# Performance work log

Measured on AMD Instinct MI355X. Metric: run time of the kernel, lower is better.

The kernel has to match this reference:

```python
"""Hybrid streaming-encoder trunk: DEPTH layers, each with macaron SwiGLU FFN halves, parallel head-group token mixing (RG-LRU | differential attention | forgetting attention) and memory cross-attention, all wrapped in sandwich RMSNorm.

Inputs:  x (BATCH, SEQ, D_MODEL), mem (BATCH, N_MEM, D_MODEL), plus per-layer stacked weights.
Output:  (BATCH, SEQ, D_MODEL).
All mixers are chunk-causal with CHUNK = 64; forgetting attention is frame-causal.
"""
import math
import jax, jax.numpy as jnp
from jax import lax
import numpy as np

D_MODEL = 2048
BATCH = 4
SEQ = 4096
DEPTH = 4

CHUNK = 64
Q_BLOCK = 128
N_MEM = 256
D_MIX = D_MODEL
LRU_WIDTH = D_MIX // 2
LRU_BLOCKS = 8
LRU_BLOCK_W = LRU_WIDTH // LRU_BLOCKS
CONV_W = 4
RGLRU_C = 8.0
DIFF_HEADS = 4
DIFF_DH = D_MIX // 4 // (2 * DIFF_HEADS)
DIFF_VD = 2 * DIFF_DH
FOX_HEADS = 4
FOX_DH = D_MIX // 4 // FOX_HEADS
XATTN_HEADS = 4
XATTN_DH = D_MODEL // XATTN_HEADS
D_FF = ((8 * D_MODEL // 3 + 255) // 256) * 256
FFN_RESIDUAL_WEIGHT = 0.5
REL_BUCKETS = 32
REL_MAX_DIST = 128
NORM_EPS = 1e-6
NEG_INF = -1e30
N_NORMS = 8

IN_SIZES = (
    LRU_WIDTH, LRU_WIDTH,
    DIFF_HEADS * 2 * DIFF_DH, DIFF_HEADS * 2 * DIFF_DH, DIFF_HEADS * DIFF_VD,
    FOX_HEADS * FOX_DH, FOX_HEADS * FOX_DH, FOX_HEADS * FOX_DH,
    FOX_HEADS,
)
D_IN = sum(IN_SIZES)
IN_SPLITS = tuple(int(v) for v in np.cumsum(IN_SIZES)[:-1])
D_CAT = LRU_WIDTH + DIFF_HEADS * DIFF_VD + FOX_HEADS * FOX_DH


def rms_norm(x, g):
    x32 = x.astype(jnp.float32)
    return x32 * lax.rsqrt(jnp.mean(x32 * x32, axis=-1, keepdims=True) + NORM_EPS) * g


def swiglu(h, w_in, w_out):
    gate, up = jnp.split(h @ w_in, 2, axis=-1)
    return (jax.nn.silu(gate) * up) @ w_out


def causal_conv(x, w, b):
    S = x.shape[1]
    xp = jnp.pad(x, ((0, 0), (CONV_W - 1, 0), (0, 0)))
    return b + sum(xp[:, k:k + S] * w[k] for k in range(CONV_W))


def _linear_recurrence_combine(c1, c2):
    a1, b1 = c1
    a2, b2 = c2
    return a1 * a2, a2 * b1 + b2


def rg_lru(x, gate_w, gate_b, lam):
    B, S, W = x.shape
    xb = x.reshape(B, S, LRU_BLOCKS, LRU_BLOCK_W)
    gates = jnp.einsum('bsnd,gnde->gbsne', xb, gate_w).reshape(2, B, S, W) + gate_b[:, None, None, :]
    r = jax.nn.sigmoid(gates[0])
    i = jax.nn.sigmoid(gates[1])
    log_a = -RGLRU_C * r * jax.nn.softplus(-lam)
    a = jnp.exp(log_a)
    b = jnp.sqrt(-jnp.expm1(2.0 * log_a)) * (i * x)
    _, hs = lax.associative_scan(_linear_recurrence_combine, (a, b), axis=1)
    return hs


def t5_bucket(rel):
    nb = REL_BUCKETS // 2
    max_exact = nb // 2
    n = jnp.abs(rel)
    large = max_exact + (jnp.log(jnp.maximum(n, max_exact).astype(jnp.float32) / max_exact)
                         / math.log(REL_MAX_DIST / max_exact) * (nb - max_exact)).astype(jnp.int32)
    large = jnp.minimum(large, nb - 1)
    return jnp.where(rel > 0, nb, 0) + jnp.where(n < max_exact, n, large)


def diff_attention(q, k, v, lam, rel_bias):
    B, S = q.shape[:2]
    scale = DIFF_DH ** -0.5
    kpos = jnp.arange(S)

    def block(i):
        start = i * Q_BLOCK
        qb = lax.dynamic_slice_in_dim(q, start, Q_BLOCK, axis=1)
        qpos = start + jnp.arange(Q_BLOCK)
        bias = rel_bias[t5_bucket(kpos[None, :] - qpos[:, None])].transpose(2, 0, 1)
        allowed = (kpos[None, :] // CHUNK) <= (qpos[:, None] // CHUNK)
        logits = jnp.einsum('bqhcd,bkhcd->bchqk', qb, k) * scale + bias[None, None]
        p = jax.nn.softmax(jnp.where(allowed, logits, NEG_INF), axis=-1)
        attn = p[:, 0] - lam * p[:, 1]
        return jnp.einsum('bhqk,bkhe->bqhe', attn, v)

    out = lax.map(block, jnp.arange(S // Q_BLOCK))
    return out.transpose(1, 0, 2, 3, 4).reshape(B, S, DIFF_HEADS, DIFF_VD)


def forgetting_attention(q, k, v, log_f):
    B, S = q.shape[:2]
    scale = FOX_DH ** -0.5
    cum = jnp.cumsum(log_f, axis=1).transpose(0, 2, 1)
    kpos = jnp.arange(S)

    def block(i):
        start = i * Q_BLOCK
        qb = lax.dynamic_slice_in_dim(q, start, Q_BLOCK, axis=1)
        cq = lax.dynamic_slice_in_dim(cum, start, Q_BLOCK, axis=2)
        qpos = start + jnp.arange(Q_BLOCK)
        allowed = kpos[None, :] <= qpos[:, None]
        logits = jnp.einsum('bqhd,bkhd->bhqk', qb, k) * scale + cq[..., :, None] - cum[..., None, :]
        p = jax.nn.softmax(jnp.where(allowed, logits, NEG_INF), axis=-1)
        return jnp.einsum('bhqk,bkhd->bqhd', p, v)

    out = lax.map(block, jnp.arange(S // Q_BLOCK))
    return out.transpose(1, 0, 2, 3, 4).reshape(B, S, FOX_HEADS, FOX_DH)


def token_mixer(h, w_in, conv_w, conv_b, gate_w, gate_b, lru_lambda, diff_lambda, subln_g,
                f_bias, rel_bias, w_out, lam_init):
    B, S, _ = h.shape
    a_x, a_y, dq, dk, dv, fq, fk, fv, fl = jnp.split(h @ w_in, IN_SPLITS, axis=-1)
    a_out = rg_lru(causal_conv(a_x, conv_w, conv_b), gate_w, gate_b, lru_lambda) * jax.nn.gelu(a_y)
    lam = (jnp.exp(jnp.sum(diff_lambda[0] * diff_lambda[1]))
           - jnp.exp(jnp.sum(diff_lambda[2] * diff_lambda[3])) + lam_init)
    d_out = diff_attention(dq.reshape(B, S, DIFF_HEADS, 2, DIFF_DH),
                           dk.reshape(B, S, DIFF_HEADS, 2, DIFF_DH),
                           dv.reshape(B, S, DIFF_HEADS, DIFF_VD), lam, rel_bias)
    d_out = rms_norm(d_out, subln_g) * (1.0 - lam_init)
    log_f = jax.nn.log_sigmoid(fl + f_bias)
    f_out = forgetting_attention(fq.reshape(B, S, FOX_HEADS, FOX_DH), fk.reshape(B, S, FOX_HEADS, FOX_DH),
                                 fv.reshape(B, S, FOX_HEADS, FOX_DH), log_f)
    cat = jnp.concatenate([a_out, d_out.reshape(B, S, -1), f_out.reshape(B, S, -1)], axis=-1)
    return cat @ w_out


def memory_cross_attention(h, mem, w_q, w_kv, w_o):
    B, S, _ = h.shape
    M = mem.shape[1]
    q = (h @ w_q).reshape(B, S, XATTN_HEADS, XATTN_DH)
    k, v = jnp.split(mem @ w_kv, 2, axis=-1)
    k = k.reshape(B, M, XATTN_HEADS, XATTN_DH)
    v = v.reshape(B, M, XATTN_HEADS, XATTN_DH)
    p = jax.nn.softmax(jnp.einsum('bqhd,bkhd->bhqk', q, k) * XATTN_DH ** -0.5, axis=-1)
    return jnp.einsum('bhqk,bkhd->bqhd', p, v).reshape(B, S, D_MODEL) @ w_o


def setup_inputs(seed: int = 0) -> dict:
    key = jax.random.key(seed)
    ks = jax.random.split(key, 22)
    nrm = jax.random.normal
    f32 = jnp.float32
    u = jax.random.uniform(ks[10], (DEPTH, LRU_WIDTH), f32, 0.9, 0.999)
    p = u ** (1.0 / RGLRU_C)
    return {
        "x": nrm(ks[0], (BATCH, SEQ, D_MODEL), f32),
        "mem": nrm(ks[1], (BATCH, N_MEM, D_MODEL), f32),
        "norm_g": 1.0 + 0.05 * nrm(ks[2], (DEPTH, N_NORMS, D_MODEL), f32),
        "ffn1_w_in": nrm(ks[3], (DEPTH, D_MODEL, 2 * D_FF), f32) * D_MODEL ** -0.5,
        "ffn1_w_out": nrm(ks[4], (DEPTH, D_FF, D_MODEL), f32) * D_FF ** -0.5,
        "w_in": nrm(ks[5], (DEPTH, D_MODEL, D_IN), f32) * D_MODEL ** -0.5,
        "conv_w": nrm(ks[6], (DEPTH, CONV_W, LRU_WIDTH), f32) * CONV_W ** -0.5,
        "conv_b": 0.01 * nrm(ks[7], (DEPTH, LRU_WIDTH), f32),
        "lru_gate_w": nrm(ks[8], (DEPTH, 2, LRU_BLOCKS, LRU_BLOCK_W, LRU_BLOCK_W), f32) * LRU_BLOCK_W ** -0.5,
        "lru_gate_b": 0.01 * nrm(ks[9], (DEPTH, 2, LRU_WIDTH), f32),
        "lru_lambda": jnp.log(p) - jnp.log1p(-p),
        "diff_lambda": 0.1 * nrm(ks[11], (DEPTH, 4, DIFF_DH), f32),
        "diff_subln_g": 1.0 + 0.05 * nrm(ks[12], (DEPTH, DIFF_VD), f32),
        "fox_f_bias": jax.random.uniform(ks[13], (DEPTH, FOX_HEADS), f32, 1.0, 5.0),
        "rel_bias": 0.5 * nrm(ks[14], (REL_BUCKETS, DIFF_HEADS), f32),
        "w_out": nrm(ks[15], (DEPTH, D_CAT, D_MODEL), f32) * D_CAT ** -0.5,
        "xattn_w_q": nrm(ks[16], (DEPTH, D_MODEL, D_MODEL), f32) * D_MODEL ** -0.5,
        "xattn_w_kv": nrm(ks[17], (DEPTH, D_MODEL, 2 * D_MODEL), f32) * D_MODEL ** -0.5,
        "xattn_w_o": nrm(ks[18], (DEPTH, D_MODEL, D_MODEL), f32) * D_MODEL ** -0.5,
        "ffn2_w_in": nrm(ks[19], (DEPTH, D_MODEL, 2 * D_FF), f32) * D_MODEL ** -0.5,
        "ffn2_w_out": nrm(ks[20], (DEPTH, D_FF, D_MODEL), f32) * D_FF ** -0.5,
    }


def reference(x, mem, norm_g, ffn1_w_in, ffn1_w_out, w_in, conv_w, conv_b, lru_gate_w, lru_gate_b,
              lru_lambda, diff_lambda, diff_subln_g, fox_f_bias, rel_bias, w_out, xattn_w_q,
              xattn_w_kv, xattn_w_o, ffn2_w_in, ffn2_w_out):
    out_dtype = x.dtype
    h = x.astype(jnp.float32)
    mem32 = mem.astype(jnp.float32)
    for l in range(DEPTH):
        g = norm_g[l]
        lam_init = 0.8 - 0.6 * math.exp(-0.3 * l)
        h = h + FFN_RESIDUAL_WEIGHT * rms_norm(swiglu(rms_norm(h, g[0]), ffn1_w_in[l], ffn1_w_out[l]), g[1])
        mix = token_mixer(rms_norm(h, g[2]), w_in[l], conv_w[l], conv_b[l], lru_gate_w[l], lru_gate_b[l],
                          lru_lambda[l], diff_lambda[l], diff_subln_g[l], fox_f_bias[l], rel_bias,
                          w_out[l], lam_init)
        h = h + rms_norm(mix, g[3])
        h = h + rms_norm(memory_cross_attention(rms_norm(h, g[4]), mem32, xattn_w_q[l], xattn_w_kv[l],
                                                xattn_w_o[l]), g[5])
        h = h + FFN_RESIDUAL_WEIGHT * rms_norm(swiglu(rms_norm(h, g[6]), ffn2_w_in[l], ffn2_w_out[l]), g[7])
    return h.astype(out_dtype)
```

## Files before the change

kernel.hip:

```cpp
#include <hip/hip_runtime.h>
#include <cstdio>
#include <cstdint>

#ifndef PROBE_DUP
#define PROBE_DUP 0u
#endif
#ifndef MK_ONE_LAUNCH
#define MK_ONE_LAUNCH 1
#endif

#define LAS __attribute__((address_space(3)))
#define GAS __attribute__((address_space(1)))
typedef unsigned short bf16;
typedef short bf16x8 __attribute__((ext_vector_type(8)));
typedef short s16x4 __attribute__((ext_vector_type(4)));
typedef float f32x2 __attribute__((ext_vector_type(2)));
typedef float f32x4 __attribute__((ext_vector_type(4)));
typedef float f32x16 __attribute__((ext_vector_type(16)));
typedef unsigned u32x2 __attribute__((ext_vector_type(2)));
typedef unsigned u32x4 __attribute__((ext_vector_type(4)));
typedef GAS unsigned gu32;

constexpr int BATCH = 4, SEQ = 4096, M = BATCH * SEQ, DM = 2048, DEPTH = 4, DFF = 5632, DIN = 5124, DINP = 5120, NMEM = 256, MROWS = BATCH * NMEM;
constexpr int LRUW = 1024;
// ... 30 lines not shown
__device__ __forceinline__ float fast_exp(float x) { return __builtin_amdgcn_exp2f(x * 1.4426950408889634f); }
__device__ __forceinline__ int crow(int r, int hi) { return (r & 3) + 8 * (r >> 2) + 4 * hi; }
#define LDS_WAIT() asm volatile("s_waitcnt lgkmcnt(0)" ::: "memory")
#define VM_WAIT() asm volatile("s_waitcnt vmcnt(0)" ::: "memory")

namespace pg8 {
constexpr int BM = 256, BK = 64, HALF = 128, HTB = HALF * BK * 2, STAGE_BYTES = 8 * HTB, NXCD = 8, WGM = 4;
__host__ __device__ __forceinline__ int lds_byte(int r, int c) { return (r >> 3) * 1024 + (r & 7) * 128 + ((((c >> 3) ^ (r >> 1)) & 7) * 16) + (c & 7) * 2; }
__host__ __device__ __forceinline__ void stage_rc(int b, int& R, int& C) { const int piece = b / 1024, sb = b % 1024, rr = sb / 128, pos = (sb % 128) / 16; R = piece * 8 + rr; C = ((pos ^ (R >> 1)) & 7) * 8; }
__host__ __device__ __forceinline__ int perm32(int rho) { const int n = rho >> 4, i = rho & 15; return 8 * (i >> 2) + 4 * n + (i & 3); }

struct Unit { int pm, pn; const char* a; const char* b; size_t ooff; };
struct Gemm { int lda, ldb, K; };

struct Ord {
    const char* A; const char* B; size_t a_tile, b_tile, b_batch; int nM, nN, G, c, ldc, ocols;
    __device__ __forceinline__ bool next(int i, Unit& u) const {
        const int nwg = nM * nN; const long L = (long)i * G + c; if (L >= nwg) return false;
        int wgid = (int)L; { const int q = nwg / NXCD, r = nwg % NXCD, xcd = wgid % NXCD, off = wgid / NXCD; wgid = (xcd < r ? xcd * (q + 1) : r * (q + 1) + (xcd - r) * q) + off; }
        const int nig = WGM * nN, gid = wgid / nig, fm = gid * WGM, gsz = (nM - fm) < WGM ? (nM - fm) : WGM;
        u.pm = fm + ((wgid % nig) % gsz); u.pn = (wgid % nig) / gsz;
        u.a = A + (size_t)u.pm * a_tile; u.b = B + (size_t)u.pn * b_tile + (size_t)(u.pm >> 4) * b_batch;
        u.ooff = (size_t)u.pm * 256 * ldc + (size_t)u.pn * ocols; return true;
    }
};
struct OrdG {
    const char* KV; const char* WQ; int G, c;
    __device__ __forceinline__ bool next(int i, Unit& u) const {
        const long L = (long)i * G + c; if (L >= 512) return false;
        const int z = (int)L >> 3, pn = (int)L & 7, l = z >> 4, b = (z >> 2) & 3, h = z & 3;
        u.pm = 0; u.pn = pn;
        u.a = KV + ((size_t)(b * 256) * 16384 + l * 4096 + h * 512) * 2;
        u.b = WQ + ((size_t)l * DM * DM + (size_t)(pn * 256) * DM + h * 512) * 2;
        u.ooff = ((size_t)(l * 4 + b) * 1024 + h * 256) * DM + pn * 256; return true;
    }
};
struct OrdU {
    const char* KV; const char* WOT; int G, c;
    __device__ __forceinline__ bool next(int i, Unit& u) const {
        const long L = (long)i * G + c; if (L >= 512) return false;
        const int z = (int)L >> 3, pm = (int)L & 7, l = z >> 4, b = (z >> 2) & 3, h = z & 3;
        u.pm = pm; u.pn = 0;
        u.a = WOT + ((size_t)l * DM * DM + (size_t)(pm * 256) * DM + h * 512) * 2;
        u.b = KV + ((size_t)(b * 256) * 16384 + l * 4096 + 2048 + h * 512) * 2;
        u.ooff = ((size_t)(l * 4 + b) * DM + pm * 256) * 1024 + h * 256; return true;
    }
};

struct EpiBf16 {
    static constexpr bool PERM = true, AFTER_DRAIN = false;
    bf16* O; int ldc; float scale; const float* rs;
    __device__ __forceinline__ void operator()(const f32x4 (&acc)[2][2][4][2], const Unit& u, int wr, int wc, int fr, int fq) const {
        bf16* base = O + u.ooff + (size_t)(wr * 64 + fr) * ldc + wc * 32 + 8 * fq;
        const float* rsp = rs ? rs + u.pm * BM + wr * 64 + fr : nullptr;
        float scv[2][4];
#pragma unroll
        for (int ai = 0; ai < 2; ++ai)
#pragma unroll
            for (int m = 0; m < 4; ++m) scv[ai][m] = rsp ? scale * rsp[ai * HALF + m * 16] : scale;
#pragma unroll
        for (int ai = 0; ai < 2; ++ai)
#pragma unroll
            for (int m = 0; m < 4; ++m) { bf16* rowp = base + (size_t)(ai * HALF + m * 16) * ldc; const float sc = scv[ai][m];
#pragma unroll
                for (int bj = 0; bj < 2; ++bj) { const f32x4 v0 = acc[ai][bj][m][0] * sc, v1 = acc[ai][bj][m][1] * sc;
                    u32x4 w; w.x = cvt_pk_bf16(v0[0], v0[1]); w.y = cvt_pk_bf16(v0[2], v0[3]); w.z = cvt_pk_bf16(v1[0], v1[1]); w.w = cvt_pk_bf16(v1[2], v1[3]);
                    *(u32x4*)(rowp + bj * HALF) = w; } }
    }
};
struct EpiSwiGLU {
    static constexpr bool PERM = true, AFTER_DRAIN = false;
    bf16* O; int ldc; const float* rs;
    __device__ __forceinline__ void operator()(const f32x4 (&acc)[2][2][4][2], const Unit& u, int wr, int wc, int fr, int fq) const {
        bf16* base = O + u.ooff + (size_t)(wr * 64 + fr) * ldc + wc * 32 + 8 * fq;
        const float* rsp = rs + u.pm * BM + wr * 64 + fr;
        float scv[2][4];
#pragma unroll
        for (int ai = 0; ai < 2; ++ai)
#pragma unroll
            for (int m = 0; m < 4; ++m) scv[ai][m] = rsp[ai * HALF + m * 16];
#pragma unroll
        for (int ai = 0; ai < 2; ++ai)
#pragma unroll
            for (int m = 0; m < 4; ++m) { bf16* rowp = base + (size_t)(ai * HALF + m * 16) * ldc; float o[8]; const float sc = scv[ai][m];
#pragma unroll
                for (int n = 0; n < 2; ++n)
#pragma unroll
                    for (int e = 0; e < 4; ++e) { const float g = acc[ai][0][m][n][e] * sc, up = acc[ai][1][m][n][e] * sc; o[n * 4 + e] = g * sigmoidf_(g) * up; }
                u32x4 w; w.x = cvt_pk_bf16(o[0], o[1]); w.y = cvt_pk_bf16(o[2], o[3]); w.z = cvt_pk_bf16(o[4], o[5]); w.w = cvt_pk_bf16(o[6], o[7]);
                *(u32x4*)rowp = w; }
    }
};
struct EpiF32 {
    static constexpr bool PERM = false, AFTER_DRAIN = false;
    float* C; int ldc;
    __device__ __forceinline__ void operator()(const f32x4 (&acc)[2][2][4][2], const Unit& u, int wr, int wc, int fr, int fq) const {
        float* base = C + u.ooff + (size_t)(wr * 64 + fr) * ldc + wc * 32 + 4 * fq;
#pragma unroll
        for (int ai = 0; ai < 2; ++ai)
#pragma unroll
            for (int m = 0; m < 4; ++m) { float* rowp = base + (size_t)(ai * HALF + m * 16) * ldc;
#pragma unroll
                for (int bj = 0; bj < 2; ++bj)
#pragma unroll
                    for (int n = 0; n < 2; ++n) *(f32x4*)(rowp + bj * HALF + n * 16) = acc[ai][bj][m][n]; }
    }
};
struct EpiSoftmax {
    static constexpr bool PERM = true, AFTER_DRAIN = true;
    bf16* O; int ldc; const float* rs;
    __device__ __forceinline__ void fused(f32x4 (&acc)[2][2][4][2], const Unit& u, int wr, int wc, int fr, int fq, LAS unsigned char* lds, int wid, int lane) const {
        LAS float* P1 = (LAS float*)lds;
        LAS float* P2 = (LAS float*)(lds + 4096);
        const float* rsp = rs + u.pm * BM + wr * 64 + fr;
#pragma unroll
        for (int ai = 0; ai < 2; ++ai)
#pragma unroll
            for (int m = 0; m < 4; ++m) { float mx = -3.0e38f; const float sc = rsp[ai * HALF + m * 16];
#pragma unroll
                for (int bj = 0; bj < 2; ++bj)
#pragma unroll
                    for (int n = 0; n < 2; ++n) { acc[ai][bj][m][n] = acc[ai][bj][m][n] * sc; const f32x4 x = acc[ai][bj][m][n]; mx = fmaxf(mx, fmaxf(fmaxf(x[0], x[1]), fmaxf(x[2], x[3]))); }
                mx = fmaxf(mx, shx(mx, 16, lane)); mx = fmaxf(mx, shx(mx, 32, lane));
                if (fq == 0) P1[(ai * HALF + wr * 64 + m * 16 + fr) * 4 + wc] = mx; }
        asm volatile("s_waitcnt lgkmcnt(0)" ::: "memory"); __builtin_amdgcn_s_barrier(); asm volatile("" ::: "memory");
#pragma unroll
        for (int ai = 0; ai < 2; ++ai)
#pragma unroll
            for (int m = 0; m < 4; ++m) { const int r = ai * HALF + wr * 64 + m * 16 + fr; const f32x4 q = *(const LAS f32x4*)(P1 + r * 4);
                const float mx = fmaxf(fmaxf(q[0], q[1]), fmaxf(q[2], q[3])) * 1.4426950408889634f; float s = 0.f;
#pragma unroll
                for (int bj = 0; bj < 2; ++bj)
#pragma unroll
                    for (int n = 0; n < 2; ++n) { f32x4 x = acc[ai][bj][m][n];
#pragma unroll
                        for (int e = 0; e < 4; ++e) { x[e] = __builtin_amdgcn_exp2f(x[e] * 1.4426950408889634f - mx); s += x[e]; }
                        acc[ai][bj][m][n] = x; }
                s += shx(s, 16, lane); s += shx(s, 32, lane);
                if (fq == 0) P2[r * 4 + wc] = s; }
        asm volatile("s_waitcnt lgkmcnt(0)" ::: "memory"); __builtin_amdgcn_s_barrier(); asm volatile("" ::: "memory");
        bf16* base = O + u.ooff + (size_t)(wr * 64 + fr) * ldc + wc * 32 + 8 * fq;
#pragma unroll
        for (int ai = 0; ai < 2; ++ai)
#pragma unroll
            for (int m = 0; m < 4; ++m) { const int r = ai * HALF + wr * 64 + m * 16 + fr; const f32x4 q = *(const LAS f32x4*)(P2 + r * 4);
                const float inv = __builtin_amdgcn_rcpf((q[0] + q[1]) + (q[2] + q[3])); bf16* rowp = base + (size_t)(ai * HALF + m * 16) * ldc;
#pragma unroll
                for (int bj = 0; bj < 2; ++bj) { const f32x4 v0 = acc[ai][bj][m][0] * inv, v1 = acc[ai][bj][m][1] * inv;
                    u32x4 w; w.x = cvt_pk_bf16(v0[0], v0[1]); w.y = cvt_pk_bf16(v0[2], v0[3]); w.z = cvt_pk_bf16(v1[0], v1[1]); w.w = cvt_pk_bf16(v1[2], v1[3]);
                    *(u32x4*)(rowp + bj * HALF) = w; } }
        asm volatile("s_waitcnt lgkmcnt(0)" ::: "memory"); __builtin_amdgcn_s_barrier(); asm volatile("" ::: "memory");
    }
};

template <class Epi, class Sched, bool ALIGN_EPI>
__device__ __forceinline__ void gemm_phase(LAS unsigned char* lds, const Gemm g, const Sched& S, const Epi& E) {
    int tid = threadIdx.x; asm volatile("" : "+v"(tid));
    const int wid = __builtin_amdgcn_readfirstlane(tid >> 6), lane = tid & 63, wr = wid >> 2, wc = wid & 3, fr = lane & 15, fq = lane >> 4;
    const int K = g.K, nt = K / BK;
    unsigned voffA[2], voffB[2];
#pragma unroll
    for (int i = 0; i < 2; ++i) { int R, C; stage_rc(tid * 16 + i * 8192, R, C); const int Rb = Epi::PERM ? ((R & ~31) + perm32(R & 31)) : R;
        voffA[i] = (unsigned)(R * g.lda + C) * 2u; voffB[i] = (unsigned)(Rb * g.ldb + C) * 2u; }
    const size_t kstep = (size_t)(BK * 2);
    const size_t hA = (size_t)HALF * g.lda * 2, hB = (size_t)HALF * g.ldb * 2;
    const unsigned ldsw = (unsigned)wid * 1024u;
    const int aoff = lds_byte(wr * 64 + fr, fq * 8), boff = lds_byte(wc * 32 + fr, fq * 8);
#define PG8_SA(b, h) (((b) * 2 + (h)) * HTB)
#define PG8_SB(b, h) ((4 + (b) * 2 + (h)) * HTB)
#define PG8_STAGE(bufoff, gbase, voff) do { _Pragma("unroll") for (int _i = 0; _i < 2; ++_i) \
        __builtin_amdgcn_global_load_lds((const unsigned*)((const char*)(gbase) + (voff)[_i]), (LAS unsigned*)(lds + (bufoff) + ldsw + _i * 8192), 16, 0, 0); } while (0)
#define PG8_LDA(dst, b, h) do { _Pragma("unroll") for (int m = 0; m < 4; ++m) _Pragma("unroll") for (int k = 0; k < 2; ++k) dst[m][k] = *(const LAS bf16x8*)(lds + PG8_SA(b, h) + (aoff ^ (k * 64)) + m * 2048); } while (0)
// ... 573 lines not shown
    u32x2 hs2[16], ap2[16], ay[16];
#pragma unroll
    for (int u = 0; u < 16; ++u) { const size_t row = row0 + u; hs2[u] = *(const u32x2*)(HS + row * LRUW + c); ap2[u] = *(const u32x2*)(AP + row * LRUW + c); ay[u] = *(const u32x2*)(proj + row * DINP + C_AY + c); }
    const float* tp = TOT + ((size_t)(b * 128) * 2) * LRUW + c;
    LAS f32x4* sl = (LAS f32x4*)lds;
    {   f32x4 Ac = {1.f, 1.f, 1.f, 1.f}, Bc = {0.f, 0.f, 0.f, 0.f};
#pragma unroll
        for (int h2 = 0; h2 < 2; ++h2) {
            f32x4 A[8], B[8];
#pragma unroll
            for (int u = 0; u < 8; ++u) { const int uu = h2 * 8 + u; const int k = wave * cg + (uu < cg ? uu : 0);
                A[u] = *(const f32x4*)(tp + (size_t)k * 2 * LRUW); B[u] = *(const f32x4*)(tp + (size_t)k * 2 * LRUW + LRUW);
                if (uu >= cg) { A[u] = (f32x4){1.f, 1.f, 1.f, 1.f}; B[u] = (f32x4){0.f, 0.f, 0.f, 0.f}; } }
#pragma unroll
            for (int u = 0; u < 8; ++u) { Bc = A[u] * Bc + B[u]; Ac = A[u] * Ac; }
        }
        sl[(wave * 64 + lane) * 2] = Ac; sl[(wave * 64 + lane) * 2 + 1] = Bc;
    }
    __syncthreads();
    f32x4 H = {0.f, 0.f, 0.f, 0.f};
#pragma unroll
    for (int sidx = 0; sidx < 8; ++sidx) { const f32x4 As = sl[(sidx * 64 + lane) * 2], Bs = sl[(sidx * 64 + lane) * 2 + 1]; H = As * H + Bs; }
    {   f32x4 A[8], B[8];
#pragma unroll
        for (int u = 0; u < 8; ++u) { const int k = ch0 + (u < wave ? u : 0);
            A[u] = *(const f32x4*)(tp + (size_t)k * 2 * LRUW); B[u] = *(const f32x4*)(tp + (size_t)k * 2 * LRUW + LRUW);
            if (u >= wave) { A[u] = (f32x4){1.f, 1.f, 1.f, 1.f}; B[u] = (f32x4){0.f, 0.f, 0.f, 0.f}; } }
#pragma unroll
        for (int u = 0; u < 8; ++u) H = A[u] * H + B[u];
    }
#pragma unroll
    for (int half = 0; half < 2; ++half) {
        if (half == 1) {
#pragma unroll
            for (int u = 0; u < 16; ++u) { const size_t row = row0 + 16 + u; hs2[u] = *(const u32x2*)(HS + row * LRUW + c); ap2[u] = *(const u32x2*)(AP + row * LRUW + c); ay[u] = *(const u32x2*)(proj + row * DINP + C_AY + c); }
            const int cc = (8 * lane) & 127;
            const f32x4 g0 = *(const f32x4*)(subg + cc) * nscale, g1 = *(const f32x4*)(subg + cc + 4) * nscale;
#pragma unroll
            for (int q = 0; q < 8; ++q) {
                const f32x4 a0 = {bflo(wa[q].x), bfhi(wa[q].x), bflo(wa[q].y), bfhi(wa[q].y)}, a1 = {bflo(wa[q].z), bfhi(wa[q].z), bflo(wa[q].w), bfhi(wa[q].w)};
                const f32x4 b0 = {bflo(wb[q].x), bfhi(wb[q].x), bflo(wb[q].y), bfhi(wb[q].y)}, b1 = {bflo(wb[q].z), bfhi(wb[q].z), bflo(wb[q].w), bfhi(wb[q].w)};
                const f32x4 c0 = a0 - b0 * lam, c1 = a1 - b1 * lam;
                float ss = (c0[0] * c0[0] + c0[1] * c0[1]) + (c0[2] * c0[2] + c0[3] * c0[3]) + (c1[0] * c1[0] + c1[1] * c1[1]) + (c1[2] * c1[2] + c1[3] * c1[3]);
                ss += shx(ss, 1, lane); ss += shx(ss, 2, lane); ss += shx(ss, 4, lane); ss += shx(ss, 8, lane);
                const float rn = __builtin_amdgcn_rsqf(ss * (1.f / 128.f) + EPS);
                const f32x4 v0 = c0 * rn * g0, v1 = c1 * rn * g1;
                u32x4 w; w.x = cvt_pk_bf16(v0[0], v0[1]); w.y = cvt_pk_bf16(v0[2], v0[3]); w.z = cvt_pk_bf16(v1[0], v1[1]); w.w = cvt_pk_bf16(v1[2], v1[3]);
                *(u32x4*)(cat + (crow0 + q) * DM + CC_DIFF + 8 * lane) = w; }
        }
#pragma unroll
        for (int u = 0; u < 16; ++u) { const size_t row = row0 + half * 16 + u;
            const f32x4 hs = {bflo(hs2[u].x), bfhi(hs2[u].x), bflo(hs2[u].y), bfhi(hs2[u].y)}, ap = {bflo(ap2[u].x), bfhi(ap2[u].x), bflo(ap2[u].y), bfhi(ap2[u].y)};
            const f32x4 v = hs + ap * H;
            u32x2 w; w.x = cvt_pk_bf16(v[0] * gelu_tanh(bflo(ay[u].x)), v[1] * gelu_tanh(bfhi(ay[u].x))); w.y = cvt_pk_bf16(v[2] * gelu_tanh(bflo(ay[u].y)), v[3] * gelu_tanh(bfhi(ay[u].y)));
            *(u32x2*)(cat + row * DM + CC_LRU + c) = w; }
    }
    __syncthreads();
}
__device__ __forceinline__ void diff_combine_rows4(size_t row0, const bf16* D1, const bf16* D2, const float* subg, float lam, float nscale, bf16* cat, int lane) {
    f32x4 a0[4], a1[4], b0[4], b1[4];
#pragma unroll
    for (int q = 0; q < 4; ++q) { const size_t o = (row0 + q) * 512 + 8 * lane;
        const u32x4 wa = *(const u32x4*)(D1 + o), wb = *(const u32x4*)(D2 + o);
        a0[q] = (f32x4){bflo(wa.x), bfhi(wa.x), bflo(wa.y), bfhi(wa.y)}; a1[q] = (f32x4){bflo(wa.z), bfhi(wa.z), bflo(wa.w), bfhi(wa.w)};
        b0[q] = (f32x4){bflo(wb.x), bfhi(wb.x), bflo(wb.y), bfhi(wb.y)}; b1[q] = (f32x4){bflo(wb.z), bfhi(wb.z), bflo(wb.w), bfhi(wb.w)}; }
    const int c = (8 * lane) & 127;
    const f32x4 g0 = *(const f32x4*)(subg + c) * nscale, g1 = *(const f32x4*)(subg + c + 4) * nscale;
#pragma unroll
    for (int q = 0; q < 4; ++q) {
        const f32x4 c0 = a0[q] - b0[q] * lam, c1 = a1[q] - b1[q] * lam;
        float ss = (c0[0] * c0[0] + c0[1] * c0[1]) + (c0[2] * c0[2] + c0[3] * c0[3]) + (c1[0] * c1[0] + c1[1] * c1[1]) + (c1[2] * c1[2] + c1[3] * c1[3]);
        ss += shx(ss, 1, lane); ss += shx(ss, 2, lane); ss += shx(ss, 4, lane); ss += shx(ss, 8, lane);
        const float rn = __builtin_amdgcn_rsqf(ss * (1.f / 128.f) + EPS);
        const f32x4 v0 = c0 * rn * g0, v1 = c1 * rn * g1;
        u32x4 w; w.x = cvt_pk_bf16(v0[0], v0[1]); w.y = cvt_pk_bf16(v0[2], v0[3]); w.z = cvt_pk_bf16(v1[0], v1[1]); w.w = cvt_pk_bf16(v1[2], v1[3]);
        *(u32x4*)(cat + (row0 + q) * DM + CC_DIFF + 8 * lane) = w; }
}
__device__ __forceinline__ int fresh_tid(int wave) { int w_ = wave; asm volatile("" : "+s"(w_)); int t_; asm volatile("v_mbcnt_lo_u32_b32 %0, -1, 0\n\tv_mbcnt_hi_u32_b32 %0, -1, %0" : "=v"(t_)); return t_ + w_ * 64; }
__device__ __forceinline__ int dequeue(unsigned* head, volatile LAS unsigned* slot, int wave) {
    if (fresh_tid(wave) == 0) *slot = __hip_atomic_fetch_add(head, 1u, __ATOMIC_RELAXED, __HIP_MEMORY_SCOPE_AGENT);
    __syncthreads(); const int v = __builtin_amdgcn_readfirstlane((int)*slot); __syncthreads(); return v;
}

__device__ __forceinline__ int dequeue_x(unsigned* heads, volatile LAS unsigned* slot, int wave, int x0, unsigned per_q) {
    if (fresh_tid(wave) == 0) {
        unsigned r = 0xFFFFFFFFu;
        for (int t = 0; t < 8; ++t) { const unsigned x = (unsigned)(x0 + t) & 7u; const unsigned i = __hip_atomic_fetch_add(heads + 16 * x, 1u, __ATOMIC_RELAXED, __HIP_MEMORY_SCOPE_AGENT); if (i < per_q) { r = (x << 7) | i; break; } }
        *slot = r;
    }
    __syncthreads(); const int v = __builtin_amdgcn_readfirstlane((int)*slot); __syncthreads(); return v;
}

constexpr int PH_PRO = 3, PH_PER_LAYER = 14, NPH = PH_PRO + DEPTH * PH_PER_LAYER;
struct Args { const float* in[21]; float* out; unsigned char* ws; int ph_lo, ph_hi; };

#define WSB(off) (((unsigned char*)karg(I_WS)) + (off))
#define P_HB   ((bf16*)WSB(WS_XN))
#define P_RS   ((float*)WSB(WS_FL + 768 * 1024))
#define P_HFF  ((bf16*)WSB(WS_HFF))
#define P_PROJ ((bf16*)WSB(WS_PROJ))
#define P_CAT  ((bf16*)WSB(WS_CAT))
#define P_PB   ((bf16*)WSB(WS_PB))
#define P_Y    ((bf16*)WSB(WS_Y))
#define P_HS   ((bf16*)WSB(WS_HS))
#define P_AP   ((bf16*)WSB(WS_AP))
#define P_D1   ((bf16*)WSB(WS_D1))
#define P_D2   ((bf16*)WSB(WS_D2))
#define P_TOT  ((float*)WSB(WS_TOT))
#define P_FL   ((float*)WSB(WS_FL))
#define P_CUM  ((float*)WSB(WS_CUM))
#define P_H    ((float*)karg(I_OUT))

#define IN(k) (lo <= (k) && (k) < hi_ph)
#define SEAM(k) do { if (IN(k) && IN((k) + 1)) { XcdBarrier bb_; bb_.bar = (unsigned*)WSB(WS_CTL) + CW_BAR; bb_.x = xb_xcc_id(); bb_.st = (volatile LAS unsigned*)(ldsb + MISC_OFF) + 8; xcd_barrier(bb_); } } while (0)
#define OPQ int bx = (int)blockIdx.x; asm volatile("" : "+s"(bx)); int lq = l; asm volatile("" : "+s"(lq)); (void)lq; \
    Ctx F; { int w_ = wave_s; asm volatile("" : "+s"(w_)); int t_; asm volatile("v_mbcnt_lo_u32_b32 %0, -1, 0\n\tv_mbcnt_hi_u32_b32 %0, -1, %0" : "=v"(t_)); t_ += w_ * 64; F.lds = (LAS unsigned char*)lds; F.tid = t_; F.lane = t_ & 63; F.wave = __builtin_amdgcn_readfirstlane(t_ >> 6); \
             F.G = gridDim.x; F.vcu = (F.G % 8 == 0) ? (bx % 8) * (F.G / 8) + bx / 8 : bx; }

template <int L>
__device__ __forceinline__ void layer_phases(const int rep, const int lo, const int hi_ph, LAS unsigned char* const ldsb, const int wave_s, unsigned char* const lds) {
        constexpr int l = L;
        const int pb = PH_PRO + PH_PER_LAYER * l;
#define LIN(k) (IN(pb + (k)) && (rep == 0 || ((PROBE_DUP >> (k)) & 1u)))
#define LSEAM(k) do { if (rep == 0 ? (IN(pb + (k)) && IN(pb + (k) + 1)) : (((PROBE_DUP >> (k)) & 1u) != 0u)) { XcdBarrier bb_; bb_.bar = (unsigned*)WSB(WS_CTL) + CW_BAR; bb_.x = xb_xcc_id(); bb_.st = (volatile LAS unsigned*)(ldsb + MISC_OFF) + 8; xcd_barrier(bb_); } } while (0)
#define NG(k) (karg(I_NORMG) + ((size_t)lq * 8 + (k)) * DM)
        if (LIN(0)) { OPQ; pg8::Gemm g{DM, DM, DM};
            pg8::Ord S{(const char*)P_HB, (const char*)WSB(WS_W1I) + (size_t)lq * 2 * DFF * DM * 2, (size_t)256 * DM * 2, (size_t)256 * DM * 2, 0, M / 256, 2 * DFF / 256, F.G, bx, DFF, 128};
            pg8::EpiSwiGLU E{P_HFF, DFF, P_RS};
            pg8::gemm_phase<pg8::EpiSwiGLU, pg8::Ord, true>(F.lds, g, S, E); }
        LSEAM(0);
        if (LIN(1)) { OPQ; pg8::Gemm g{DFF, DFF, DFF};
            pg8::Ord S{(const char*)P_HFF, (const char*)WSB(WS_W1O) + (size_t)lq * DM * DFF * 2, (size_t)256 * DFF * 2, (size_t)256 * DFF * 2, 0, M / 256, DM / 256, F.G, bx, DM, 256};
            pg8::EpiBf16 E{P_Y, DM, 1.f, nullptr};
            pg8::gemm_phase<pg8::EpiBf16, pg8::Ord, true>(F.lds, g, S, E); }
        LSEAM(1);
        if (LIN(2)) { OPQ; norm_phase(F, nullptr, P_HB, P_Y, 0.5f, NG(1), NG(2), P_HB, P_RS, nullptr, karg(I_WIN) + (size_t)lq * DM * DIN + DINP, P_FL); }
        LSEAM(2);
        if (LIN(3)) { OPQ;
            if (bx < 16 && F.wave == 0) cum_wave(P_FL, karg(I_FBIAS) + lq * 4, P_CUM, bx, F.lane);
            pg8::Gemm g{DM, DM, DM};
            pg8::Ord S{(const char*)P_HB, (const char*)WSB(WS_WIN) + (size_t)lq * DINP * DM * 2, (size_t)256 * DM * 2, (size_t)256 * DM * 2, 0, M / 256, DINP / 256, F.G, bx, DINP, 256};
            pg8::EpiBf16 E{P_PROJ, DINP, 1.f, P_RS};
            pg8::gemm_phase<pg8::EpiBf16, pg8::Ord, true>(F.lds, g, S, E); }
        LSEAM(3);
        if (LIN(4)) { OPQ;
            char* alds = (char*)lds;
            unsigned* qhead = (unsigned*)WSB(WS_CTL) + CW_Q + 128 * lq;
            const int xq = (int)(xb_xcc_id() & 7u);
            volatile LAS unsigned* qslot = (volatile LAS unsigned*)(ldsb + MISC_OFF) + 16;
            constexpr unsigned PER_Q = 128;
#define IS_LRU(i_) (((i_) & 127) < 32)
#define DEQ() dequeue_x(qhead, qslot, F.wave, xq, PER_Q)
            {
                float* tb = (float*)(alds + att::OFF_T5); const float* relb = karg(I_RELB);
                for (int i = F.tid; i < 4 * 192; i += 512) { const int h = i / 192, t = i - 192 * h; float v = 0.f;
                    if (t >= 1) { const int rel = t - 128, n = rel < 0 ? -rel : rel;
                        int bk = n < 8 ? n : (n >= 91 ? 15 : n >= 64 ? 14 : n >= 46 ? 13 : n >= 32 ? 12 : n >= 23 ? 11 : n >= 16 ? 10 : n >= 12 ? 9 : 8);
                        if (rel > 0) bk += 16;
                        v = (relb[bk * 4 + h] - relb[15 * 4 + h]) * (1.f / SCALE_DIFF); }
                    tb[i] = v; }
            }
            int qi = DEQ();
            while (qi >= 0) {
              if (IS_LRU(qi)) {
                const int li = (qi >> 7) * 32 + (qi & 127);
                for (int half = 0; half < 2; ++half)
                    lru_local_item(li * 16 + half * 8 + F.wave, F.lds + F.wave * 8704, F.lds + att::OFF_OST + F.wave * 4096, P_PROJ, karg(I_CONVW) + (size_t)lq * 4 * LRUW, karg(I_CONVB) + (size_t)lq * LRUW, (const bf16*)WSB(WS_GW) + (size_t)lq * 2 * 8 * 16384,
                                   karg(I_GATEB) + (size_t)lq * 2 * LRUW, karg(I_LAM) + (size_t)lq * LRUW, P_HS, P_AP, P_TOT, fresh_tid(F.wave) & 63);
                qi = DEQ();
                continue;
              }
#define MK_BLK(B_, E_, KIND_, i_) do { const int j_ = ((i_) & 127) - 32, s_ = j_ / 6, r_ = j_ - 6 * s_; KIND_ = r_ >> 1; const int bh_ = 2 * ((i_) >> 7) + (r_ & 1), qb_ = 15 - s_, b_ = bh_ >> 2, h_ = bh_ & 3; \
        const size_t rowb_ = (size_t)b_ * SEQ; const bf16* PR_ = P_PROJ; \
        if (KIND_ == 0) { B_.Q = PR_ + (rowb_ + (size_t)qb_ * 256) * DINP + C_FQ + h_ * 128; B_.K = PR_ + rowb_ * DINP + C_FK + h_ * 128; B_.V = PR_ + rowb_ * DINP + C_FV + h_ * 128; B_.kcb = 0; \
                          E_.out = P_CAT + (rowb_ + (size_t)qb_ * 256) * DM + CC_FOX + h_ * 128; E_.ld = DM; } \
        else { const int c_ = KIND_ - 1; B_.Q = PR_ + (rowb_ + (size_t)qb_ * 256) * DINP + C_DQ + h_ * 128 + c_ * 64; B_.K = PR_ + rowb_ * DINP + C_DK + h_ * 128; B_.V = PR_ + rowb_ * DINP + C_DV + h_ * 128; B_.kcb = c_ * 128; \
               E_.out = (c_ ? P_D2 : P_D1) + (rowb_ + (size_t)qb_ * 256) * 512 + h_ * 128; E_.ld = 512; } \
        B_.P0 = qb_ * 256; B_.bh = bh_; } while (0)
              {
                att::Seam S;
                { att::Blk cur; att::EpiCtx Ec; int kc; MK_BLK(cur, Ec, kc, qi); (void)kc; att::attn_prime<0>(cur, alds, S); }
                for (;;) {
                    const int qn = DEQ();
                    const bool na = qn >= 0 && !IS_LRU(qn);
                    att::Blk cur, nxt; att::EpiCtx Ec, En; int kc, kn;
                    MK_BLK(cur, Ec, kc, qi);
                    { const int qx = na ? qn : qi; MK_BLK(nxt, En, kn, qx); (void)kn; (void)En; }
                    if (kc == 0) {
                        const float* cg = P_CUM + (size_t)cur.bh * SEQ; float* cl = (float*)(alds + att::OFF_CUM); const int nk = cur.P0 + 256;
                        { const int t2 = fresh_tid(F.wave); for (int i = t2 * 4; i < nk; i += 2048) *(f32x4*)(cl + i) = *(const f32x4*)(cg + i); }
                        __syncthreads();
                        att::attn_block<0>(cur, nxt, alds, S, Ec, (const float*)(alds + att::OFF_CUM));
                    } else {
                        att::attn_block<1>(cur, nxt, alds, S, Ec, (const float*)(alds + att::OFF_T5) + 192 * (cur.bh & 3));
                    }
                    qi = qn;
                    if (!na) break;
                }
                __syncthreads();
              }
            }
#undef MK_BLK
#undef IS_LRU
#undef DEQ
        }
        LSEAM(4);
        if (LIN(5)) { OPQ; const int gw = F.vcu * 8 + F.wave, NGW = F.G * 8;
            const float lam_init = lq == 0 ? 0.2f : lq == 1 ? 0.3555090675909693f : lq == 2 ? 0.4707130183435842f : 0.5560582041556405f;
            const float* dl = karg(I_DLAM) + (size_t)lq * 4 * 64;
            const float s1 = wave_sum(dl[F.lane] * dl[64 + F.lane], F.lane), s2 = wave_sum(dl[128 + F.lane] * dl[192 + F.lane], F.lane);
            const float lamv = fast_exp(s1) - fast_exp(s2) + lam_init;
            for (int it = F.vcu; it < BATCH * 4 * 16; it += F.G) lru_fix_group(it, F.lds, P_PROJ, P_HS, P_AP, P_TOT, P_CAT, F.wave, F.lane, P_D1, P_D2, karg(I_SUBG) + (size_t)lq * 128, lamv, 1.f - lam_init); }
        LSEAM(5);
        if (LIN(6)) { OPQ; pg8::Gemm g{DM, DM, DM};
            pg8::Ord S{(const char*)P_CAT, (const char*)WSB(WS_WOUT) + (size_t)lq * DM * DM * 2, (size_t)256 * DM * 2, (size_t)256 * DM * 2, 0, M / 256, DM / 256, F.G, bx, DM, 256};
            pg8::EpiBf16 E{P_Y, DM, 1.f, nullptr};
            pg8::gemm_phase<pg8::EpiBf16, pg8::Ord, true>(F.lds, g, S, E); }
        LSEAM(6);
        if (LIN(7)) { OPQ; norm_phase(F, nullptr, P_HB, P_Y, 1.f, NG(3), nullptr, P_HB, P_RS, nullptr, nullptr, nullptr); }
        LSEAM(7);
        if (LIN(8)) { OPQ; pg8::Gemm g{DM, DM, DM};
            pg8::Ord S{(const char*)P_HB, (const char*)WSB(WS_G) + (size_t)lq * 4 * 1024 * DM * 2, (size_t)256 * DM * 2, (size_t)256 * DM * 2, (size_t)1024 * DM * 2, M / 256, 4, F.G, bx, 1024, 256};
            pg8::EpiSoftmax E{P_PB, 1024, P_RS};
            pg8::gemm_phase<pg8::EpiSoftmax, pg8::Ord, false>(F.lds, g, S, E); }
        LSEAM(8);
        if (LIN(9)) { OPQ; pg8::Gemm g{1024, 1024, 1024};
            pg8::Ord S{(const char*)P_PB, (const char*)WSB(WS_UT) + (size_t)lq * 4 * DM * 1024 * 2, (size_t)256 * 1024 * 2, (size_t)256 * 1024 * 2, (size_t)DM * 1024 * 2, M / 256, DM / 256, F.G, bx, DM, 256};
            pg8::EpiBf16 E{P_Y, DM, 1.f, nullptr};
            pg8::gemm_phase<pg8::EpiBf16, pg8::Ord, true>(F.lds, g, S, E); }
        LSEAM(9);
        if (LIN(10)) { OPQ; norm_phase(F, nullptr, P_HB, P_Y, 1.f, NG(5), nullptr, P_HB, P_RS, nullptr, nullptr, nullptr); }
        LSEAM(10);
        if (LIN(11)) { OPQ; pg8::Gemm g{DM, DM, DM};
            pg8::Ord S{(const char*)P_HB, (const char*)WSB(WS_W2I) + (size_t)lq * 2 * DFF * DM * 2, (size_t)256 * DM * 2, (size_t)256 * DM * 2, 0, M / 256, 2 * DFF / 256, F.G, bx, DFF, 128};
            pg8::EpiSwiGLU E{P_HFF, DFF, P_RS};
            pg8::gemm_phase<pg8::EpiSwiGLU, pg8::Ord, true>(F.lds, g, S, E); }
        LSEAM(11);
        if (LIN(12)) { OPQ; pg8::Gemm g{DFF, DFF, DFF};
            pg8::Ord S{(const char*)P_HFF, (const char*)WSB(WS_W2O) + (size_t)lq * DM * DFF * 2, (size_t)256 * DFF * 2, (size_t)256 * DFF * 2, 0, M / 256, DM / 256, F.G, bx, DM, 256};
            pg8::EpiBf16 E{P_Y, DM, 1.f, nullptr};
            pg8::gemm_phase<pg8::EpiBf16, pg8::Ord, true>(F.lds, g, S, E); }
        LSEAM(12);
        if (LIN(13)) { OPQ; norm_phase(F, nullptr, P_HB, P_Y, 0.5f, NG(7), nullptr, (lq + 1 < DEPTH) ? P_HB : nullptr, P_RS, (lq + 1 < DEPTH) ? nullptr : P_H, nullptr, nullptr);
            if (l + 1 < DEPTH && rep == 0) { __syncthreads(); prologue_convert(F, WSB(0), lq + 1, lq + 2, false); } }
        LSEAM(13);
#undef LIN
#undef LSEAM
#undef NG
}

__global__ void __launch_bounds__(512, 2) trunk_fwd(Args args) {
    extern __shared__ __attribute__((aligned(16))) unsigned char lds[];
    LAS unsigned char* const ldsb = (LAS unsigned char*)lds;
    const int wave_s = __builtin_amdgcn_readfirstlane((int)threadIdx.x >> 6);
    for (int u = threadIdx.x; u < (LDS_BYTES - LDSCTL_OFF) / 4; u += 512) ((LAS unsigned*)(ldsb + LDSCTL_OFF))[u] = 0u;
    __syncthreads();
    const int lo = args.ph_lo, hi_ph = args.ph_hi;
    if (hi_ph - lo > 1) (void)xcd_barrier_post((unsigned*)WSB(WS_CTL) + CW_BAR, (volatile LAS unsigned*)(ldsb + MISC_OFF) + 8);
    { const int l = 0;
    if (IN(0)) { OPQ; prologue_convert(F, WSB(0), 0, 1, true); __syncthreads();
        norm_phase(F, karg(I_X), nullptr, nullptr, 0.f, nullptr, nullptr, P_HB, P_RS, nullptr, nullptr, nullptr); }
    SEAM(0);
    if (IN(1)) { OPQ; pg8::Gemm g{DM, DM, DM};
        pg8::Ord S{(const char*)WSB(WS_MEMB), (const char*)WSB(WS_WKVT), (size_t)256 * DM * 2, (size_t)256 * DM * 2, 0, MROWS / 256, DEPTH * 2 * DM / 256, F.G, bx, DEPTH * 2 * DM, 256};
        pg8::EpiBf16 E{(bf16*)WSB(WS_KVALL), DEPTH * 2 * DM, 1.f, nullptr};
        pg8::gemm_phase<pg8::EpiBf16, pg8::Ord, true>(F.lds, g, S, E); }
    SEAM(1);
    if (IN(2)) { OPQ;
        { pg8::Gemm g{DEPTH * 2 * DM, DM, 512}; pg8::OrdG S{(const char*)WSB(WS_KVALL), (const char*)WSB(WS_WQB), F.G, bx};
          pg8::EpiBf16 E{(bf16*)WSB(WS_G), DM, SCALE_X, nullptr};
          pg8::gemm_phase<pg8::EpiBf16, pg8::OrdG, true>(F.lds, g, S, E); }
        { pg8::Gemm g{DM, DEPTH * 2 * DM, 512}; pg8::OrdU S{(const char*)WSB(WS_KVALL), (const char*)WSB(WS_WOT), F.G, bx};
          pg8::EpiBf16 E{(bf16*)WSB(WS_UT), 1024, 1.f, nullptr};
          pg8::gemm_phase<pg8::EpiBf16, pg8::OrdU, true>(F.lds, g, S, E); }
    }
    SEAM(2);
    }

    layer_phases<0>(0, lo, hi_ph, ldsb, wave_s, lds); if (PROBE_DUP) layer_phases<0>(1, lo, hi_ph, ldsb, wave_s, lds);
    layer_phases<1>(0, lo, hi_ph, ldsb, wave_s, lds); if (PROBE_DUP) layer_phases<1>(1, lo, hi_ph, ldsb, wave_s, lds);
    layer_phases<2>(0, lo, hi_ph, ldsb, wave_s, lds); if (PROBE_DUP) layer_phases<2>(1, lo, hi_ph, ldsb, wave_s, lds);
    layer_phases<3>(0, lo, hi_ph, ldsb, wave_s, lds); if (PROBE_DUP) layer_phases<3>(1, lo, hi_ph, ldsb, wave_s, lds);
#undef IN
#undef SEAM
}

extern "C" void kernel_launch(void* const* d_in, const int* in_sizes, int n_in, void* d_out, int out_size, void* d_ws, size_t ws_size, hipStream_t stream) {
// ... 23 lines not shown
```

Measured before the change: 12.36 ms.

## Use a single global work queue for mixer phase and fast sigmoid in SwiGLU epilogue

The token-mixer phase drops the per-XCC sharded queues with interleaved LRU and attention items. It now uses one global atomic counter that hands out all LRU items first, then attention blocks ordered by query block descending across all batch-heads. The SwiGLU GEMM epilogue also computes silu through exp2 and a hardware reciprocal instead of the sigmoid helper. This trades XCC-local scheduling for simpler, globally balanced dispatch, which may raise cross-XCC atomic contention and lose L2 locality of K/V reads. It also drops the trailing __syncthreads after the attention loop.

```diff
diff --git a/kernel.hip b/kernel.hip
--- a/kernel.hip
+++ b/kernel.hip
@@ -136,12 +136,14 @@
 #pragma unroll
         for (int ai = 0; ai < 2; ++ai)
 #pragma unroll
-            for (int m = 0; m < 4; ++m) { bf16* rowp = base + (size_t)(ai * HALF + m * 16) * ldc; float o[8]; const float sc = scv[ai][m];
-#pragma unroll
-                for (int n = 0; n < 2; ++n)
-#pragma unroll
-                    for (int e = 0; e < 4; ++e) { const float g = acc[ai][0][m][n][e] * sc, up = acc[ai][1][m][n][e] * sc; o[n * 4 + e] = g * sigmoidf_(g) * up; }
-                u32x4 w; w.x = cvt_pk_bf16(o[0], o[1]); w.y = cvt_pk_bf16(o[2], o[3]); w.z = cvt_pk_bf16(o[4], o[5]); w.w = cvt_pk_bf16(o[6], o[7]);
+            for (int m = 0; m < 4; ++m) { bf16* rowp = base + (size_t)(ai * HALF + m * 16) * ldc; const float sc = scv[ai][m];
+                const float scl = -1.4426950408889634f * sc, sc2 = sc * sc; f32x4 o4[2];
+#pragma unroll
+                for (int n = 0; n < 2; ++n) { const f32x4 g = acc[ai][0][m][n], up = acc[ai][1][m][n]; const f32x4 t = g * scl;
+                    f32x4 d = (f32x4){__builtin_amdgcn_exp2f(t[0]), __builtin_amdgcn_exp2f(t[1]), __builtin_amdgcn_exp2f(t[2]), __builtin_amdgcn_exp2f(t[3])} + 1.f;
+                    const f32x4 r = {__builtin_amdgcn_rcpf(d[0]), __builtin_amdgcn_rcpf(d[1]), __builtin_amdgcn_rcpf(d[2]), __builtin_amdgcn_rcpf(d[3])};
+                    o4[n] = ((g * up) * sc2) * r; }
+                u32x4 w; w.x = cvt_pk_bf16(o4[0][0], o4[0][1]); w.y = cvt_pk_bf16(o4[0][2], o4[0][3]); w.z = cvt_pk_bf16(o4[1][0], o4[1][1]); w.w = cvt_pk_bf16(o4[1][2], o4[1][3]);
                 *(u32x4*)rowp = w; }
     }
 };
@@ -881,15 +883,6 @@
     __syncthreads(); const int v = __builtin_amdgcn_readfirstlane((int)*slot); __syncthreads(); return v;
 }
 
-__device__ __forceinline__ int dequeue_x(unsigned* heads, volatile LAS unsigned* slot, int wave, int x0, unsigned per_q) {
-    if (fresh_tid(wave) == 0) {
-        unsigned r = 0xFFFFFFFFu;
-        for (int t = 0; t < 8; ++t) { const unsigned x = (unsigned)(x0 + t) & 7u; const unsigned i = __hip_atomic_fetch_add(heads + 16 * x, 1u, __ATOMIC_RELAXED, __HIP_MEMORY_SCOPE_AGENT); if (i < per_q) { r = (x << 7) | i; break; } }
-        *slot = r;
-    }
-    __syncthreads(); const int v = __builtin_amdgcn_readfirstlane((int)*slot); __syncthreads(); return v;
-}
-
 constexpr int PH_PRO = 3, PH_PER_LAYER = 14, NPH = PH_PRO + DEPTH * PH_PER_LAYER;
 struct Args { const float* in[21]; float* out; unsigned char* ws; int ph_lo, ph_hi; };
 
@@ -944,12 +937,9 @@
         LSEAM(3);
         if (LIN(4)) { OPQ;
             char* alds = (char*)lds;
-            unsigned* qhead = (unsigned*)WSB(WS_CTL) + CW_Q + 128 * lq;
-            const int xq = (int)(xb_xcc_id() & 7u);
+            unsigned* qhead = (unsigned*)WSB(WS_CTL) + CW_Q + 64 * lq;
             volatile LAS unsigned* qslot = (volatile LAS unsigned*)(ldsb + MISC_OFF) + 16;
-            constexpr unsigned PER_Q = 128;
-#define IS_LRU(i_) (((i_) & 127) < 32)
-#define DEQ() dequeue_x(qhead, qslot, F.wave, xq, PER_Q)
+            constexpr int N_LRU_ITEMS = 256, N_ITEMS = 256 + 768;
             {
                 float* tb = (float*)(alds + att::OFF_T5); const float* relb = karg(I_RELB);
                 for (int i = F.tid; i < 4 * 192; i += 512) { const int h = i / 192, t = i - 192 * h; float v = 0.f;
@@ -959,32 +949,28 @@
                         v = (relb[bk * 4 + h] - relb[15 * 4 + h]) * (1.f / SCALE_DIFF); }
                     tb[i] = v; }
             }
-            int qi = DEQ();
-            while (qi >= 0) {
-              if (IS_LRU(qi)) {
-                const int li = (qi >> 7) * 32 + (qi & 127);
+            int qi = dequeue(qhead, qslot, F.wave);
+            while (qi < N_LRU_ITEMS) {
                 for (int half = 0; half < 2; ++half)
-                    lru_local_item(li * 16 + half * 8 + F.wave, F.lds + F.wave * 8704, F.lds + att::OFF_OST + F.wave * 4096, P_PROJ, karg(I_CONVW) + (size_t)lq * 4 * LRUW, karg(I_CONVB) + (size_t)lq * LRUW, (const bf16*)WSB(WS_GW) + (size_t)lq * 2 * 8 * 16384,
-                                   karg(I_GATEB) + (size_t)lq * 2 * LRUW, karg(I_LAM) + (size_t)lq * LRUW, P_HS, P_AP, P_TOT, fresh_tid(F.wave) & 63);
-                qi = DEQ();
-                continue;
-              }
-#define MK_BLK(B_, E_, KIND_, i_) do { const int j_ = ((i_) & 127) - 32, s_ = j_ / 6, r_ = j_ - 6 * s_; KIND_ = r_ >> 1; const int bh_ = 2 * ((i_) >> 7) + (r_ & 1), qb_ = 15 - s_, b_ = bh_ >> 2, h_ = bh_ & 3; \
+                    lru_local_item(qi * 16 + half * 8 + F.wave, F.lds + F.wave * 8704, F.lds + att::OFF_OST + F.wave * 4096, P_PROJ, karg(I_CONVW) + (size_t)lq * 4 * LRUW, karg(I_CONVB) + (size_t)lq * LRUW, (const bf16*)WSB(WS_GW) + (size_t)lq * 2 * 8 * 16384,
+                                   karg(I_GATEB) + (size_t)lq * 2 * LRUW, karg(I_LAM) + (size_t)lq * LRUW, P_HS, P_AP, P_TOT, F.lane);
+                qi = dequeue(qhead, qslot, F.wave);
+            }
+#define MK_BLK(B_, E_, KIND_, i_) do { const int j_ = (i_) - N_LRU_ITEMS, s_ = j_ / 48, r_ = j_ - 48 * s_; KIND_ = r_ >> 4; const int bh_ = r_ & 15, qb_ = 15 - s_, b_ = bh_ >> 2, h_ = bh_ & 3; \
         const size_t rowb_ = (size_t)b_ * SEQ; const bf16* PR_ = P_PROJ; \
         if (KIND_ == 0) { B_.Q = PR_ + (rowb_ + (size_t)qb_ * 256) * DINP + C_FQ + h_ * 128; B_.K = PR_ + rowb_ * DINP + C_FK + h_ * 128; B_.V = PR_ + rowb_ * DINP + C_FV + h_ * 128; B_.kcb = 0; \
                           E_.out = P_CAT + (rowb_ + (size_t)qb_ * 256) * DM + CC_FOX + h_ * 128; E_.ld = DM; } \
         else { const int c_ = KIND_ - 1; B_.Q = PR_ + (rowb_ + (size_t)qb_ * 256) * DINP + C_DQ + h_ * 128 + c_ * 64; B_.K = PR_ + rowb_ * DINP + C_DK + h_ * 128; B_.V = PR_ + rowb_ * DINP + C_DV + h_ * 128; B_.kcb = c_ * 128; \
                E_.out = (c_ ? P_D2 : P_D1) + (rowb_ + (size_t)qb_ * 256) * 512 + h_ * 128; E_.ld = 512; } \
         B_.P0 = qb_ * 256; B_.bh = bh_; } while (0)
-              {
+            if (qi < N_ITEMS) {
                 att::Seam S;
                 { att::Blk cur; att::EpiCtx Ec; int kc; MK_BLK(cur, Ec, kc, qi); (void)kc; att::attn_prime<0>(cur, alds, S); }
                 for (;;) {
-                    const int qn = DEQ();
-                    const bool na = qn >= 0 && !IS_LRU(qn);
+                    const int qn = dequeue(qhead, qslot, F.wave);
                     att::Blk cur, nxt; att::EpiCtx Ec, En; int kc, kn;
                     MK_BLK(cur, Ec, kc, qi);
-                    { const int qx = na ? qn : qi; MK_BLK(nxt, En, kn, qx); (void)kn; (void)En; }
+                    { const int qx = qn < N_ITEMS ? qn : qi; MK_BLK(nxt, En, kn, qx); (void)kn; (void)En; }
                     if (kc == 0) {
                         const float* cg = P_CUM + (size_t)cur.bh * SEQ; float* cl = (float*)(alds + att::OFF_CUM); const int nk = cur.P0 + 256;
                         { const int t2 = fresh_tid(F.wave); for (int i = t2 * 4; i < nk; i += 2048) *(f32x4*)(cl + i) = *(const f32x4*)(cg + i); }
@@ -993,15 +979,11 @@
                     } else {
                         att::attn_block<1>(cur, nxt, alds, S, Ec, (const float*)(alds + att::OFF_T5) + 192 * (cur.bh & 3));
                     }
+                    if (qn >= N_ITEMS) break;
                     qi = qn;
-                    if (!na) break;
                 }
-                __syncthreads();
-              }
             }
 #undef MK_BLK
-#undef IS_LRU
-#undef DEQ
         }
         LSEAM(4);
         if (LIN(5)) { OPQ; const int gw = F.vcu * 8 + F.wave, NGW = F.G * 8;
```

New measurement: 12.28 ms, median of 2. About the same (-0.7%).
